# Kernel tuning notes

Hardware: AMD Instinct MI355X
Metric: run time of the kernel (lower is better)

The kernel has to match this reference:

```python
import math
import jax, jax.numpy as jnp
from jax import lax

D_MODEL = 4096
BATCH = 4
SEQ = 2048
DEPTH = 1
DEC_BATCH = 128
DEC_SEQ = 4

SSD_HEADS = 64
SSD_HEAD_DIM = 64
D_SSD = SSD_HEADS * SSD_HEAD_DIM
SSD_GROUPS = 8
SSD_STATE = 128
SSD_CONV = 4
SSD_CHUNK = 128
CONV_DIM = D_SSD + 2 * SSD_GROUPS * SSD_STATE
DT_MIN = 1e-3
DT_MAX = 1e-1
SG_CHUNK = 128
SG_GROUPS = 8
D_SG = 2048
SG_HEAD_DIM = D_SG // SG_GROUPS
IN_SPLITS = (D_SSD,
             D_SSD + CONV_DIM,
             D_SSD + CONV_DIM + SSD_HEADS,
             D_SSD + CONV_DIM + SSD_HEADS + D_SG,
             D_SSD + CONV_DIM + SSD_HEADS + 2 * D_SG,
             D_SSD + CONV_DIM + SSD_HEADS + 2 * D_SG + D_MODEL)
D_IN = D_SSD + CONV_DIM + SSD_HEADS + 2 * D_SG + 2 * D_MODEL
N_GROUPS = 8
EXPERTS_PER_GROUP = 4
N_EXPERTS = N_GROUPS * EXPERTS_PER_GROUP
D_EXPERT = 512
TOP_K = 2
ALPHA = (2 * DEPTH) ** 0.25
BETA = (8 * DEPTH) ** -0.25
LN_EPS = 1e-5
RMS_EPS = 1e-5


def layer_norm(x, g, b):
    xf = x.astype(jnp.float32)
    mu = jnp.mean(xf, -1, keepdims=True)
    var = jnp.mean(jnp.square(xf - mu), -1, keepdims=True)
    return ((xf - mu) * lax.rsqrt(var + LN_EPS)).astype(x.dtype) * g + b


def grouped_rms_norm(y, g):
    b, l, d = y.shape
    yf = y.astype(jnp.float32).reshape(b, l, SSD_GROUPS, d // SSD_GROUPS)
    yf = yf * lax.rsqrt(jnp.mean(yf * yf, -1, keepdims=True) + RMS_EPS)
    return yf.reshape(b, l, d).astype(y.dtype) * g


def causal_conv(xbc, buf, w, bias):
    l = xbc.shape[1]
    xp = jnp.concatenate([buf.astype(xbc.dtype), xbc], axis=1)
    y = bias
    for k in range(SSD_CONV):
        y = y + w[k] * xp[:, k:k + l]
    return y, xp[:, -(SSD_CONV - 1):]


def ssd_chunked(x, dt, a, bm, cm, s0):
    f32 = jnp.float32
    b, l = x.shape[:2]
    q = min(SSD_CHUNK, l)
    pad = (-l) % q
    x, dt, bm, cm = (jnp.pad(t.astype(f32), [(0, 0), (0, pad)] + [(0, 0)] * (t.ndim - 2))
                     for t in (x, dt, bm, cm))
    nc = (l + pad) // q
    hpg = SSD_HEADS // SSD_GROUPS
    x = x.reshape(b, nc, q, SSD_GROUPS, hpg, SSD_HEAD_DIM)
    dt = dt.reshape(b, nc, q, SSD_GROUPS, hpg)
    bm = bm.reshape(b, nc, q, SSD_GROUPS, SSD_STATE)
    cm = cm.reshape(b, nc, q, SSD_GROUPS, SSD_STATE)
    a_cs = jnp.cumsum(dt * a.reshape(SSD_GROUPS, hpg), axis=2)
    causal = jnp.tril(jnp.ones((q, q), dtype=bool))[:, :, None, None]
    seg = a_cs[:, :, :, None] - a_cs[:, :, None, :]
    decay = jnp.exp(jnp.where(causal, seg, -jnp.inf))
    scores = jnp.einsum('bcign,bcjgn->bcijg', cm, bm)
    y_diag = jnp.einsum('bcijgk,bcjgkp->bcigkp', scores[..., None] * decay * dt[:, :, None], x)
    to_end = jnp.exp(a_cs[:, :, -1:] - a_cs) * dt
    states = jnp.einsum('bcjgn,bcjgkp->bcgkpn', bm, x * to_end[..., None])
    chunk_decay = jnp.exp(a_cs[:, :, -1])

    def step(s, inp):
        st, dc = inp
        return s * dc[..., None, None] + st, s

    s0 = s0.astype(f32).reshape(b, SSD_GROUPS, hpg, SSD_HEAD_DIM, SSD_STATE)
    s_fin, s_prev = lax.scan(step, s0, (jnp.moveaxis(states, 1, 0), jnp.moveaxis(chunk_decay, 1, 0)))
    s_prev = jnp.moveaxis(s_prev, 0, 1)
    y_off = jnp.einsum('bcign,bcgkpn->bcigkp', cm, s_prev) * jnp.exp(a_cs)[..., None]
    y = (y_diag + y_off).reshape(b, nc * q, SSD_HEADS, SSD_HEAD_DIM)[:, :l]
    return y, s_fin.reshape(b, SSD_HEADS, SSD_HEAD_DIM, SSD_STATE)


def spatial_gating(u, v, sg_w, sg_b):
    b, l = u.shape[:2]
    pad = (-l) % SG_CHUNK
    nc = (l + pad) // SG_CHUNK
    vp = jnp.pad(v, ((0, 0), (0, pad), (0, 0))).reshape(b, nc, SG_CHUNK, SG_GROUPS, SG_HEAD_DIM)
    mixed = jnp.einsum('gij,bcjgd->bcigd', jnp.tril(sg_w), vp) + sg_b.T[:, :, None]
    return u * mixed.reshape(b, nc * SG_CHUNK, D_SG)[:, :l]


def gated_mixer(x, conv_buf, ssm_state, p):
    b, l, _ = x.shape
    h = jnp.einsum('bld,de->ble', x, p['w_in'])
    z, xbc, dt_raw, u, v, gate_ssd, gate_sg = jnp.split(h, IN_SPLITS, axis=-1)
    xbc, new_buf = causal_conv(xbc, conv_buf, p['conv_w'], p['conv_b'])
    xbc = jax.nn.silu(xbc)
    xs, bm, cm = jnp.split(xbc, [D_SSD, D_SSD + SSD_GROUPS * SSD_STATE], axis=-1)
    xs = xs.reshape(b, l, SSD_HEADS, SSD_HEAD_DIM)
    dt = jax.nn.softplus(dt_raw.astype(jnp.float32) + p['dt_bias'].astype(jnp.float32))
    a = -jnp.exp(p['a_log'].astype(jnp.float32))
    y, new_state = ssd_chunked(xs, dt, a, bm.reshape(b, l, SSD_GROUPS, SSD_STATE),
                               cm.reshape(b, l, SSD_GROUPS, SSD_STATE), ssm_state)
    y = y.astype(x.dtype) + p['d_skip'][:, None] * xs
    y_ssd = grouped_rms_norm(y.reshape(b, l, D_SSD) * jax.nn.silu(z), p['ssd_norm_g'])
    u = jax.nn.gelu(u)
    v = layer_norm(jax.nn.gelu(v), p['sg_ln_g'], p['sg_ln_b'])
    y_sg = spatial_gating(u, v, p['sg_w'], p['sg_b'])
    merged = (jax.nn.sigmoid(gate_ssd) * jnp.einsum('ble,ed->bld', y_ssd, p['p_ssd'])
              + jax.nn.sigmoid(gate_sg) * jnp.einsum('ble,ed->bld', y_sg, p['p_sg']))
    out = jnp.einsum('bld,de->ble', merged, p['w_out'])
    return out, new_buf, new_state.astype(ssm_state.dtype), v


def hier_moe(x, p):
    b, l, d = x.shape
    xf = x.reshape(b * l, d)
    t = xf.shape[0]
    g_logits = jnp.einsum('td,dg->tg', xf, p['w_router_group']).astype(jnp.float32) + p['b_router_group']
    grp = jnp.argmax(g_logits, -1)
    p_grp = jnp.take_along_axis(jax.nn.softmax(g_logits, -1), grp[:, None], -1)
    e_logits = (jnp.einsum('td,de->te', xf, p['w_router_expert']).astype(jnp.float32)
                + p['b_router_expert']).reshape(t, N_GROUPS, EXPERTS_PER_GROUP)
    e_in = jnp.take_along_axis(e_logits, grp[:, None, None], 1)[:, 0]
    top_v, top_i = lax.top_k(e_in, TOP_K)
    top_w = jax.nn.softmax(top_v, -1) * p_grp
    expert_id = grp[:, None] * EXPERTS_PER_GROUP + top_i
    gates = jnp.sum(jax.nn.one_hot(expert_id, N_EXPERTS, dtype=jnp.float32) * top_w[..., None], axis=1)
    gates = gates.astype(x.dtype)
    y = jnp.zeros_like(xf)
    for g in range(N_GROUPS):
        sl = slice(g * EXPERTS_PER_GROUP, (g + 1) * EXPERTS_PER_GROUP)
        hg = jnp.einsum('td,edf->tef', xf, p['w_gate'][sl])
        hu = jnp.einsum('td,edf->tef', xf, p['w_up'][sl])
        hh = jax.nn.silu(hg) * hu * gates[:, sl, None]
        y = y + jnp.einsum('tef,efd->td', hh, p['w_down'][sl])
    return y.reshape(b, l, d)


def decoder_layer(x, conv_buf, ssm_state, p):
    m, new_buf, new_state, v = gated_mixer(x, conv_buf, ssm_state, p)
    x = layer_norm(ALPHA * x + m, p['ln1_g'], p['ln1_b'])
    x = layer_norm(ALPHA * x + hier_moe(x, p), p['ln2_g'], p['ln2_b'])
    return x, new_buf, new_state, v


def setup_inputs(seed: int = 0) -> dict:
    key = jax.random.key(seed)
    ks = jax.random.split(key, 32)
    f32 = jnp.float32
    L = DEPTH

    def nrm(i, shape, scale):
        return jax.random.normal(ks[i], shape, f32) * scale

    dt0 = jnp.exp(jax.random.uniform(ks[0], (L, SSD_HEADS), f32, math.log(DT_MIN), math.log(DT_MAX)))
    return {
        'x_prompt': nrm(1, (BATCH, SEQ, D_MODEL), 1.0),
        'x_sample': nrm(2, (DEC_BATCH, DEC_SEQ, D_MODEL), 1.0),
        'state_ssd': nrm(3, (L, DEC_BATCH, SSD_HEADS, SSD_HEAD_DIM, SSD_STATE), 0.1),
        'state_ssd_conv': nrm(4, (L, DEC_BATCH, SSD_CONV - 1, CONV_DIM), 1.0),
        'w_in': nrm(5, (L, D_MODEL, D_IN), D_MODEL ** -0.5),
        'conv_w': nrm(6, (L, SSD_CONV, CONV_DIM), SSD_CONV ** -0.5),
        'conv_b': nrm(7, (L, CONV_DIM), 0.02),
        'dt_bias': dt0 + jnp.log(-jnp.expm1(-dt0)),
        'a_log': jnp.log(jax.random.uniform(ks[8], (L, SSD_HEADS), f32, 1.0, 16.0)),
        'd_skip': 1.0 + nrm(9, (L, SSD_HEADS), 0.1),
        'ssd_norm_g': 1.0 + nrm(10, (L, D_SSD), 0.02),
        'sg_ln_g': 1.0 + nrm(11, (L, D_SG), 0.02),
        'sg_ln_b': nrm(12, (L, D_SG), 0.02),
        'sg_w': nrm(13, (L, SG_GROUPS, SG_CHUNK, SG_CHUNK), SG_CHUNK ** -0.5),
        'sg_b': 1.0 + nrm(14, (L, SG_GROUPS, SG_CHUNK), 0.02),
        'p_ssd': nrm(15, (L, D_SSD, D_MODEL), BETA * D_SSD ** -0.5),
        'p_sg': nrm(16, (L, D_SG, D_MODEL), BETA * D_SG ** -0.5),
        'w_out': nrm(17, (L, D_MODEL, D_MODEL), BETA * D_MODEL ** -0.5),
        'ln1_g': 1.0 + nrm(18, (L, D_MODEL), 0.02),
        'ln1_b': nrm(19, (L, D_MODEL), 0.02),
        'w_router_group': nrm(20, (L, D_MODEL, N_GROUPS), D_MODEL ** -0.5),
        'b_router_group': nrm(21, (L, N_GROUPS), 0.01),
        'w_router_expert': nrm(22, (L, D_MODEL, N_EXPERTS), D_MODEL ** -0.5),
        'b_router_expert': nrm(23, (L, N_EXPERTS), 0.01),
        'w_gate': nrm(24, (L, N_EXPERTS, D_MODEL, D_EXPERT), BETA * D_MODEL ** -0.5),
        'w_up': nrm(25, (L, N_EXPERTS, D_MODEL, D_EXPERT), BETA * D_MODEL ** -0.5),
        'w_down': nrm(26, (L, N_EXPERTS, D_EXPERT, D_MODEL), BETA * D_EXPERT ** -0.5),
        'ln2_g': 1.0 + nrm(27, (L, D_MODEL), 0.02),
        'ln2_b': nrm(28, (L, D_MODEL), 0.02),
    }


def reference(x_prompt, x_sample, state_ssd, state_ssd_conv, w_in, conv_w, conv_b, dt_bias, a_log,
              d_skip, ssd_norm_g, sg_ln_g, sg_ln_b, sg_w, sg_b, p_ssd, p_sg, w_out, ln1_g, ln1_b,
              w_router_group, b_router_group, w_router_expert, b_router_expert, w_gate, w_up, w_down,
              ln2_g, ln2_b):
    st_p, buf_p, st_s, buf_s, v_s = [], [], [], [], []
    for l in range(DEPTH):
        p = dict(w_in=w_in[l], conv_w=conv_w[l], conv_b=conv_b[l], dt_bias=dt_bias[l], a_log=a_log[l],
                 d_skip=d_skip[l], ssd_norm_g=ssd_norm_g[l], sg_ln_g=sg_ln_g[l], sg_ln_b=sg_ln_b[l],
                 sg_w=sg_w[l], sg_b=sg_b[l], p_ssd=p_ssd[l], p_sg=p_sg[l], w_out=w_out[l],
                 ln1_g=ln1_g[l], ln1_b=ln1_b[l], w_router_group=w_router_group[l],
                 b_router_group=b_router_group[l], w_router_expert=w_router_expert[l],
                 b_router_expert=b_router_expert[l], w_gate=w_gate[l], w_up=w_up[l], w_down=w_down[l],
                 ln2_g=ln2_g[l], ln2_b=ln2_b[l])
        bp = x_prompt.shape[0]
        zero_buf = jnp.zeros((bp, SSD_CONV - 1, CONV_DIM), x_prompt.dtype)
        zero_state = jnp.zeros((bp, SSD_HEADS, SSD_HEAD_DIM, SSD_STATE), x_prompt.dtype)
        x_prompt, nb_p, ns_p, _ = decoder_layer(x_prompt, zero_buf, zero_state, p)
        x_sample, nb_s, ns_s, nv_s = decoder_layer(x_sample, state_ssd_conv[l], state_ssd[l], p)
        st_p.append(ns_p)
        buf_p.append(nb_p)
        st_s.append(ns_s)
        buf_s.append(nb_s)
        v_s.append(nv_s)
    ssd_state_prompt = jnp.stack(st_p)
    ssd_conv_prompt = jnp.stack(buf_p)
# ... rest of the reference not shown
```

## Files before the change

kernel.hip:

```cpp
#include <hip/hip_runtime.h>
#include <cstdio>
#include <cstdint>
namespace pg8 {
#define PG8_LAS __attribute__((address_space(3)))
typedef unsigned short bf16_t;
typedef short bf16x8 __attribute__((ext_vector_type(8)));
typedef float f32x4 __attribute__((ext_vector_type(4)));
typedef unsigned u32x4 __attribute__((ext_vector_type(4)));
typedef unsigned u32x2_f8 __attribute__((ext_vector_type(2)));
constexpr int BM = 256, BK = 64, HALF = 128, HTB = HALF * BK * 2  , STAGE_BYTES = 8 * HTB, NXCD = 8, WGM = 8;

__host__ __device__ __forceinline__ int lds_byte(int r, int c) { const int st = (r >> 4) * 2 + (c >> 5), rr = r & 15, cc = c & 31, ob = rr * 64 + cc * 2; return st * 1024 + (ob ^ (((ob >> 9) & 1) << 5)); }
__host__ __device__ __forceinline__ void stage_rc(int b, int& R, int& C) { const int st = b / 1024, sb = b % 1024, swz = sb ^ (((sb >> 9) & 1) << 5); R = (st >> 1) * 16 + swz / 64; C = (st & 1) * 32 + (swz % 64) / 2; }
__host__ __device__ __forceinline__ int perm32(int rho) { const int n = rho >> 4, i = rho & 15; return 8 * (i >> 2) + 4 * n + (i & 3); }

struct Unit { int pm, pn; };
struct Gemm { const bf16_t* A; const bf16_t* Bt; int M, N, K; const unsigned* sA = nullptr; const unsigned* sB = nullptr; };

struct StaticOrder {
    int nM, nN, nwg, G, c;
    __host__ __device__ void init(int M, int N, int G_, int c_) { nM = M / BM; nN = N / BM; nwg = nM * nN; G = G_; c = c_; }
    __host__ __device__ bool next(int i, Unit& u) const { return at((long)i * G + c, u); }
    __host__ __device__ bool at(long L, Unit& u) const {
        if (L >= nwg) return false;
        int wgid = (int)L; { const int q = nwg / NXCD, r = nwg % NXCD, xcd = wgid % NXCD, off = wgid / NXCD; wgid = (xcd < r ? xcd * (q + 1) : r * (q + 1) + (xcd - r) * q) + off; }
        const int nig = WGM * nN, gid = wgid / nig, fm = gid * WGM, gsz = (nM - fm) < WGM ? (nM - fm) : WGM;
        u.pm = fm + ((wgid % nig) % gsz); u.pn = (wgid % nig) / gsz; return true;
    }
    __device__ __forceinline__ void a_ready(const Unit&) const {}
    __device__ __forceinline__ void done(const Unit&) const {}
};

struct SelOrder {
    int kind, c;
    __host__ __device__ void init(int, int, int c_, int kind_) { kind = kind_; c = c_; }
    __host__ __device__ bool next(int i, Unit& u) const {
        const int x = c & 7, lc = c >> 3; const bool big = x < 2;
        const int sz0 = big ? 8 : 6, sz1 = big ? 21 : 18, sz2 = big ? 3 : 8;
        const int cn0 = kind ? 0 : 8, cn1 = kind ? 11 : 2, cn2 = kind ? (big ? 13 : 9) : (big ? 1 : 3);
        const int cls = lc < sz0 ? 0 : (lc < sz0 + sz1 ? 1 : 2), lin = lc - (cls == 0 ? 0 : (cls == 1 ? sz0 : sz0 + sz1)), mycn = cls == 0 ? cn0 : (cls == 1 ? cn1 : cn2);
        if (i >= mycn) return false;
        int s = lin + sz0 * (cn0 < i ? cn0 : i) + sz1 * (cn1 < i ? cn1 : i) + sz2 * (cn2 < i ? cn2 : i);
        if (cls > 0 && cn0 > i) s += sz0;
        if (cls > 1 && cn1 > i) s += sz1;
        StaticOrder S; S.init(34 * BM, (kind ? 56 : 25) * BM, 256, c);
        const int nrx = S.nwg / NXCD + (x < S.nwg % NXCD ? 1 : 0), nex = kind ? 32 : 2;
        if (s < nrx) { S.at((long)s * NXCD + x, u); const int j = u.pn; u.pn = kind ? (j < 16 ? j : (j < 24 ? j + 24 : j + 32)) : (j < 24 ? j + 16 : 88); return true; }
        const int e = nex * x + (s - nrx);
        u.pm = kind ? (e >> 3) : 32 + (e >> 3); u.pn = 48 + (e & 7); return true;
    }
    __device__ __forceinline__ void a_ready(const Unit&) const {}
    __device__ __forceinline__ void done(const Unit&) const {}
};
typedef float f32x2_cv __attribute__((ext_vector_type(2))); typedef __bf16 bf16x2_cv __attribute__((ext_vector_type(2)));
__device__ __forceinline__ unsigned cvt_pk_bf16(float lo, float hi) { const f32x2_cv v = {lo, hi}; const bf16x2_cv b = __builtin_convertvector(v, bf16x2_cv); return __builtin_bit_cast(unsigned, b); }
__device__ __forceinline__ int e8m0_of(float am) { const int eb = (int)((__builtin_bit_cast(unsigned, am) >> 23) & 0xffu) - 7; return eb < 1 ? 1 : eb; }
__device__ __forceinline__ float e8m0_inv(int byte) { return __builtin_bit_cast(float, (unsigned)(254 - byte) << 23); }
__device__ __forceinline__ unsigned pk4_fp8(float a, float b, float c, float d) { int w = __builtin_amdgcn_cvt_pk_fp8_f32(a, b, 0, false); w = __builtin_amdgcn_cvt_pk_fp8_f32(c, d, w, true); return (unsigned)w; }
constexpr int T_ROWS = 8704, T_PROMPT = 8192, LDH = 22784;
constexpr int C_Z = 0, C_XBC = 4096, C_U = 10240, C_V = 12288, C_G1 = 14336, C_G2 = 18432, C_DT = 22528;
constexpr float ALPHA_DN = 1.189207115002721f;

__device__ __forceinline__ float sigm(float a) { return __builtin_amdgcn_rcpf(1.0f + __builtin_amdgcn_exp2f(-1.4426950408889634f * a)); }
__device__ __forceinline__ float bflo(unsigned w) { return __builtin_bit_cast(float, w << 16); }
__device__ __forceinline__ float bfhi(unsigned w) { return __builtin_bit_cast(float, w & 0xffff0000u); }

struct EpiIn {
    static constexpr bool PERM = true, AFTER_DRAIN = false, MIDK = false;
    bf16_t* H; float* dtb; const float* dt_bias; unsigned char* G8;
    __device__ __forceinline__ void operator()(const f32x4 (&acc)[2][2][4][2], const Unit& u, int wr, int wc, int fr, int fq) const {
        const int pn = u.pn, row0 = u.pm * BM + wr * 64 + fr;
        if (pn >= 88) {
            if (wc < 2) {
                const int c0 = wc * 32 + 8 * fq;
                const f32x4 b0 = *(const f32x4*)(dt_bias + c0), b1 = *(const f32x4*)(dt_bias + c0 + 4);
#pragma unroll
                for (int ai = 0; ai < 2; ++ai)
#pragma unroll
                    for (int m = 0; m < 4; ++m) {
                        f32x4 v0 = acc[ai][0][m][0] + b0, v1 = acc[ai][0][m][1] + b1;
#pragma unroll
                        for (int j = 0; j < 4; ++j) { v0[j] = v0[j] > 20.f ? v0[j] : log1pf(expf(v0[j])); v1[j] = v1[j] > 20.f ? v1[j] : log1pf(expf(v1[j])); }
                        float* o = dtb + (size_t)(row0 + ai * HALF + m * 16) * 64 + c0;
                        *(f32x4*)o = v0; *(f32x4*)(o + 4) = v1;
                    }
            }
            return;
        }
        if (pn >= 56) {
            unsigned char* gp = G8 + (size_t)row0 * 8192 + (size_t)((pn - 56) >> 4) * 4096 + ((pn - 56) & 15) * 256 + (wc * 4 + fq) * 16;
#pragma unroll
            for (int ai = 0; ai < 2; ++ai)
#pragma unroll
                for (int m = 0; m < 4; ++m) { u32x4 w;
#pragma unroll
                    for (int bj = 0; bj < 2; ++bj)
#pragma unroll
                        for (int n = 0; n < 2; ++n) { unsigned d = 0u;
#pragma unroll
                            for (int j = 0; j < 4; ++j) d = __builtin_amdgcn_cvt_pk_u8_f32(fmaxf(sigm(acc[ai][bj][m][n][j]) * 255.0f, 1.0f), j, d);
                            w[bj * 2 + n] = d; }
// ... 59 lines not shown
                am = fmaxf(am, __shfl_xor(am, 16)); am = fmaxf(am, __shfl_xor(am, 32)); rmax[ai * 4 + m] = am;
                asm volatile("" ::: "memory"); }
        const int lr = wr * 64 + (int)(rrow & 15u);
        if (fq == 0) {
#pragma unroll
            for (int i = 0; i < 8; ++i) X[(lr + (i >> 2) * HALF + (i & 3) * 16) * 4 + wc] = rmax[i]; }
        asm volatile("s_waitcnt lgkmcnt(0)" ::: "memory"); __builtin_amdgcn_s_barrier(); asm volatile("" ::: "memory");
        unsigned sw[2] = {0u, 0u};
#pragma unroll
        for (int ai = 0; ai < 2; ++ai)
#pragma unroll
            for (int m = 0; m < 4; ++m) { const unsigned row = rrow + (unsigned)(ai * HALF + m * 16);
                const f32x4 x4 = *(const PG8_LAS f32x4*)(X + (lr + ai * HALF + m * 16) * 4);
                const int sb = e8m0_of(fmaxf(fmaxf(x4[0], x4[1]), fmaxf(x4[2], x4[3]))); const float inv = e8m0_inv(sb); sw[ai] |= (unsigned)sb << (8 * m);
#pragma unroll
                for (int bj = 0; bj < 2; ++bj) { const f32x4 v0 = acc[ai][bj][m][0] * inv, v1 = acc[ai][bj][m][1] * inv;
                    *(u32x2_f8*)(O + (size_t)row * 4096 + cc + bj * HALF) = (u32x2_f8){pk4_fp8(v0[0], v0[1], v0[2], v0[3]), pk4_fp8(v1[0], v1[1], v1[2], v1[3])}; } }
        if (wc == 0 && fq == 0) { unsigned* sp = SA + ((size_t)(u.pm * 16 + u.pn) * 2 + wr) * 32 + (rrow & 15u); sp[0] = sw[0]; sp[16] = sw[1]; }
    }
};

struct EpiRes {
    static constexpr bool PERM = true, AFTER_DRAIN = false, MIDK = false;
    const bf16_t* xb; bf16_t* R;
    __device__ __forceinline__ void operator()(const f32x4 (&acc)[2][2][4][2], const Unit& u, int wr, int wc, int fr, int fq) const {
        const int row0 = u.pm * BM + wr * 64 + fr, col0 = u.pn * BM + wc * 32 + 8 * fq;
#pragma unroll
        for (int ai = 0; ai < 2; ++ai)
#pragma unroll
            for (int m = 0; m < 4; ++m) { const size_t off = (size_t)(row0 + ai * HALF + m * 16) * 4096 + col0;
#pragma unroll
                for (int bj = 0; bj < 2; ++bj) { const u32x4 x = *(const u32x4*)(xb + off + bj * HALF);
                    const f32x4 v0 = (f32x4){bflo(x.x), bfhi(x.x), bflo(x.y), bfhi(x.y)} * ALPHA_DN + acc[ai][bj][m][0], v1 = (f32x4){bflo(x.z), bfhi(x.z), bflo(x.w), bfhi(x.w)} * ALPHA_DN + acc[ai][bj][m][1];
                    u32x4 w; w.x = cvt_pk_bf16(v0[0], v0[1]); w.y = cvt_pk_bf16(v0[2], v0[3]); w.z = cvt_pk_bf16(v1[0], v1[1]); w.w = cvt_pk_bf16(v1[2], v1[3]);
                    *(u32x4*)(R + off + bj * HALF) = w; } }
    }
};

struct EpiGU {
    static constexpr bool PERM = true, AFTER_DRAIN = false, MIDK = false;
    const float* gws; unsigned char* Hm;
    __device__ __forceinline__ void operator()(const f32x4 (&acc)[2][2][4][2], const Unit& u, int wr, int wc, int fr, int fq) const {
        const int pnl = u.pn & 15, el = pnl >> 2, row0 = u.pm * BM + wr * 64 + fr, col0 = pnl * 128 + wc * 32 + 8 * fq;
#pragma unroll
        for (int ai = 0; ai < 2; ++ai)
#pragma unroll
            for (int m = 0; m < 4; ++m) { const size_t row = (size_t)(row0 + ai * HALF + m * 16); const float gw = gws[row * 4 + el];
                f32x4 v0, v1;
#pragma unroll
                for (int j = 0; j < 4; ++j) { const float g0 = acc[ai][0][m][0][j], g1 = acc[ai][0][m][1][j];
                    v0[j] = g0 * sigm(g0) * acc[ai][1][m][0][j] * gw; v1[j] = g1 * sigm(g1) * acc[ai][1][m][1][j] * gw; }
                int w0 = __builtin_amdgcn_cvt_pk_bf8_f32(v0[0], v0[1], 0, false); w0 = __builtin_amdgcn_cvt_pk_bf8_f32(v0[2], v0[3], w0, true);
                int w1 = __builtin_amdgcn_cvt_pk_bf8_f32(v1[0], v1[1], 0, false); w1 = __builtin_amdgcn_cvt_pk_bf8_f32(v1[2], v1[3], w1, true);
                *(u32x2_f8*)(Hm + row * 2048 + col0) = (u32x2_f8){(unsigned)w0, (unsigned)w1}; }
    }
};

struct EpiDown {
    static constexpr bool PERM = true, AFTER_DRAIN = false, MIDK = false;
    const int* tokmap; const bf16_t* x1; bf16_t* R2;
    __device__ __forceinline__ void operator()(const f32x4 (&acc)[2][2][4][2], const Unit& u, int wr, int wc, int fr, int fq) const {
        const int pnl = u.pn & 15, row0 = u.pm * BM + wr * 64 + fr, col0 = pnl * BM + wc * 32 + 8 * fq;
        int tok[8];
#pragma unroll
        for (int i = 0; i < 8; ++i) tok[i] = tokmap[row0 + (i >> 2) * HALF + (i & 3) * 16];
#pragma unroll
        for (int ai = 0; ai < 2; ++ai)
#pragma unroll
            for (int m = 0; m < 4; ++m) { const int tk = tok[ai * 4 + m];
                if (tk >= 0) { const bf16_t* xr = x1 + (size_t)tk * 4096 + col0; bf16_t* rp = R2 + (size_t)tk * 4096 + col0;
                    const u32x4 xa = *(const u32x4*)xr, xb = *(const u32x4*)(xr + HALF);
#pragma unroll
                    for (int bj = 0; bj < 2; ++bj) { const u32x4 x = bj ? xb : xa;
                        const f32x4 v0 = (f32x4){bflo(x.x), bfhi(x.x), bflo(x.y), bfhi(x.y)} * ALPHA_DN + acc[ai][bj][m][0], v1 = (f32x4){bflo(x.z), bfhi(x.z), bflo(x.w), bfhi(x.w)} * ALPHA_DN + acc[ai][bj][m][1];
                        u32x4 w; w.x = cvt_pk_bf16(v0[0], v0[1]); w.y = cvt_pk_bf16(v0[2], v0[3]); w.z = cvt_pk_bf16(v1[0], v1[1]); w.w = cvt_pk_bf16(v1[2], v1[3]);
                        *(u32x4*)(rp + bj * HALF) = w; } } }
    }
};

struct MoeOrder {
    int tb[9]; int G, c;
    __device__ __forceinline__ void init(const unsigned* cnt, int G_, int c_) { G = G_; c = c_; tb[0] = 0;
#pragma unroll
        for (int g = 0; g < 8; ++g) tb[g + 1] = tb[g] + (int)((__builtin_amdgcn_readfirstlane(cnt[g]) + 255u) >> 8); }
    __device__ __forceinline__ bool next(int i, Unit& u) const {
        const int L = i * G + c; if (L >= tb[8] * 16) return false;
        const int rt = L >> 4, pnl = L & 15; int g = 0;
#pragma unroll
        for (int k = 1; k < 8; ++k) g += (rt >= tb[k]) ? 1 : 0;
        u.pm = rt; u.pn = g * 16 + pnl; return true;
    }
    __device__ __forceinline__ void a_ready(const Unit&) const {}
    __device__ __forceinline__ void done(const Unit&) const {}
};
typedef int i32x4_f8 __attribute__((ext_vector_type(4))); typedef int i32x8_f8 __attribute__((ext_vector_type(8)));
__device__ __forceinline__ i32x8_f8 cat8(const bf16x8 a, const bf16x8 b) { return __builtin_shufflevector(__builtin_bit_cast(i32x4_f8, a), __builtin_bit_cast(i32x4_f8, b), 0, 1, 2, 3, 4, 5, 6, 7); }
template <int OA, int OB, int BFMT> __device__ __forceinline__ f32x4 mfma8(const i32x8_f8 a, const i32x8_f8 b, const f32x4 c, int sa, int sb) { return __builtin_amdgcn_mfma_scale_f32_16x16x128_f8f6f4(a, b, c, 0, BFMT, OA, sa, OB, sb); }
template <class Epi, class Sched, bool ALIGN_EPI = false, bool SP2 = false, int F8 = 0>
__device__ __forceinline__ void gemm_phase(PG8_LAS unsigned char* lds, const Gemm g, const Sched& S, const Epi& E) {
    const int tid = threadIdx.x, wid = __builtin_amdgcn_readfirstlane(tid >> 6), lane = tid & 63, wr = wid >> 2, wc = wid & 3, fr = lane & 15, fq = lane >> 4;
    const int K = g.K, nt = K / BK;
    unsigned voffA[2], voffB[2];
#pragma unroll
    for (int i = 0; i < 2; ++i) { int R, C; stage_rc(tid * 16 + i * 8192, R, C); const int Rb = Epi::PERM ? ((R & ~31) + perm32(R & 31)) : R;
        voffA[i] = (unsigned)(R * K + C) * 2u; voffB[i] = (unsigned)(Rb * K + C) * 2u; }
    const size_t kstep = (size_t)(BK * 2);
    const size_t hstep = (size_t)HALF * K * 2;
    const size_t tstep = 2 * hstep;
    const unsigned ldsw = (unsigned)wid * 1024u;
    const int aoff = lds_byte(wr * 64 + fr, fq * 8), boff = lds_byte(wc * 32 + fr, fq * 8);
#define PG8_SA(b, h) (((b) * 2 + (h)) * HTB)
#define PG8_SB(b, h) ((4 + (b) * 2 + (h)) * HTB)
#define PG8_STAGE(bufoff, gbase, voff) do { _Pragma("unroll") for (int _i = 0; _i < 2; ++_i) { unsigned _vo = (voff)[_i]; if constexpr (F8 != 0) asm volatile("" : "+v"(_vo)); \
        __builtin_amdgcn_global_load_lds((const unsigned*)((const char*)(gbase) + _vo), (PG8_LAS unsigned*)(lds + (bufoff) + ldsw + _i * 8192), 16, 0, 0); } } while (0)
#define PG8_LDA(dst, b, h) do { _Pragma("unroll") for (int m = 0; m < 4; ++m) _Pragma("unroll") for (int k = 0; k < 2; ++k) dst[m][k] = *(const PG8_LAS bf16x8*)(lds + PG8_SA(b, h) + aoff + m * 2048 + k * 1024); } while (0)
#define PG8_LDB(dst, b, h) do { _Pragma("unroll") for (int n = 0; n < 2; ++n) _Pragma("unroll") for (int k = 0; k < 2; ++k) dst[n][k] = *(const PG8_LAS bf16x8*)(lds + PG8_SB(b, h) + boff + n * 2048 + k * 1024); } while (0)
#define PG8_M8(ai, bj, m, n, At, Bt) acc[ai][bj][m][n] = mfma8<(bj) * 2 + (n), (m), (F8 == 2 ? 1 : 0)>(cat8(Bt[n][0], Bt[n][1]), cat8(At[m][0], At[m][1]), acc[ai][bj][m][n], (int)sBk, (int)sAc[ai])
#define PG8_MMA(ai, bj, At, Bt) do { __builtin_amdgcn_s_setprio(1); if constexpr (F8 != 0) { PG8_M8(ai, bj, 0, 0, At, Bt); PG8_M8(ai, bj, 0, 1, At, Bt); PG8_M8(ai, bj, 1, 0, At, Bt); PG8_M8(ai, bj, 1, 1, At, Bt); \
        PG8_M8(ai, bj, 2, 0, At, Bt); PG8_M8(ai, bj, 2, 1, At, Bt); PG8_M8(ai, bj, 3, 0, At, Bt); PG8_M8(ai, bj, 3, 1, At, Bt); } else { \
        _Pragma("unroll") for (int m = 0; m < 4; ++m) _Pragma("unroll") for (int n = 0; n < 2; ++n) _Pragma("unroll") for (int k = 0; k < 2; ++k) \
        acc[ai][bj][m][n] = __builtin_amdgcn_mfma_f32_16x16x32_bf16(Bt[n][k], At[m][k], acc[ai][bj][m][n], 0, 0, 0); } __builtin_amdgcn_s_setprio(0); } while (0)
#define PG8_WAIT_V(n) asm volatile("s_waitcnt vmcnt(" #n ")" ::: "memory")
#define PG8_WAIT_L(n) asm volatile("s_waitcnt lgkmcnt(" #n ")" ::: "memory")
#define PG8_BAR __builtin_amdgcn_s_barrier()
#define PG8_SCHED __builtin_amdgcn_sched_barrier(0)
    Unit cur, nxt; int ui = 0;
    if (!S.next(0, cur)) return;
    f32x4 acc[2][2][4][2];
#pragma unroll
    for (int a = 0; a < 2; ++a)
#pragma unroll
        for (int b = 0; b < 2; ++b)
#pragma unroll
            for (int m = 0; m < 4; ++m)
#pragma unroll
                for (int n = 0; n < 2; ++n) acc[a][b][m][n] = (f32x4){0.f, 0.f, 0.f, 0.f};
    bf16x8 At[4][2], B0[2][2], B1[2][2];
    const char* cA = (const char*)g.A + (size_t)cur.pm * tstep; const char* cB = (const char*)g.Bt + (size_t)cur.pn * tstep;
    const char* cS = nullptr; const char* nS = nullptr; unsigned sBk = 0, sBx = 0, sBy = 0, sAc[2] = {0, 0};
    const unsigned soff = (unsigned)(wc * 128 + lane * 2) * 4u, saoff = (unsigned)(wr * 32 + fr) * 4u;
    const size_t sstep = (size_t)(nt >> 1) * 2048;
    if constexpr (F8 != 0) { cS = (const char*)g.sB + (size_t)cur.pn * sstep; sBx = *(const unsigned*)(cS + soff); sBy = *(const unsigned*)(cS + soff + 4); }
    if constexpr (F8 == 1) { const char* sa = (const char*)g.sA + (size_t)cur.pm * 256; sAc[0] = *(const unsigned*)(sa + saoff); sAc[1] = *(const unsigned*)(sa + saoff + 64); }
    if constexpr (F8 == 2) { sAc[0] = 0x7f7f7f7fu; sAc[1] = 0x7f7f7f7fu; }
    const char* cSA = nullptr; const char* nSA = nullptr; unsigned sAn[2] = {0, 0}; const size_t sastep = (size_t)(nt >> 1) * 256;
    if constexpr (F8 == 3) { cSA = (const char*)g.sA + (size_t)cur.pm * sastep; sAc[0] = *(const unsigned*)(cSA + saoff); sAc[1] = *(const unsigned*)(cSA + saoff + 64); }
    S.a_ready(cur);
// ... 69 lines not shown
                    for (int n = 0; n < 2; ++n) acc[a][b][m][n] = (f32x4){0.f, 0.f, 0.f, 0.f};
        cur = nxt; cA = nA; cB = nB; ++ui;
        if constexpr (F8 != 0) cS = nS;
        if constexpr (F8 == 3) cSA = nSA;
        if constexpr (F8 == 1) { const char* sa = (const char*)g.sA + (size_t)cur.pm * 256; sAc[0] = *(const unsigned*)(sa + saoff); sAc[1] = *(const unsigned*)(sa + saoff + 64); }
        if constexpr (ALIGN_EPI) { if (wr == 1) PG8_BAR; }
    }
    PG8_WAIT_V(0);
    if constexpr (!ALIGN_EPI) { if (wr == 0) PG8_BAR; }
    PG8_BAR;
    if constexpr (Epi::AFTER_DRAIN) { E.fused(acc, cur, wr, wc, fr, fq, lds, wid, lane); S.done(cur); }
#undef PG8_SA
#undef PG8_SB
#undef PG8_STAGE
#undef PG8_LDA
#undef PG8_LDB
#undef PG8_MMA
#undef PG8_M8
#undef PG8_WAIT_V
#undef PG8_WAIT_L
#undef PG8_BAR
#undef PG8_SCHED
}
}
constexpr int NWAVES = 8, NTHR = 512;
constexpr int T = 8704, TP = 8192, DM = 4096, LDH = pg8::LDH;
constexpr int C_Z = pg8::C_Z, C_XBC = pg8::C_XBC, C_U = pg8::C_U, C_V = pg8::C_V, C_G1 = pg8::C_G1, C_G2 = pg8::C_G2;
constexpr int XG_ROWS = 10752;
constexpr float LN_EPS = 1e-5f, RMS_EPS = 1e-5f;
constexpr size_t MiB = 1u << 20;
constexpr size_t WS_CTL = 0, CTL_ZERO_BYTES = 64 * 1024;
constexpr size_t WS_WIN = 1 * MiB;
constexpr size_t WS_WP = WS_WIN + 178 * MiB;
constexpr size_t WS_WOUT = WS_WP + 48 * MiB;
constexpr size_t WS_WGU = WS_WOUT + 32 * MiB;
constexpr size_t WS_WDN = WS_WGU + 256 * MiB;
constexpr size_t WS_XB = WS_WDN + 128 * MiB;
constexpr size_t WS_H = WS_XB + 68 * MiB;
constexpr size_t WS_XG = WS_H, WS_HM = WS_H + 96 * MiB;
constexpr size_t WS_SBGU = WS_WGU + 128 * MiB, WS_SBDN = WS_WGU + 132 * MiB, WS_SAXG = WS_WGU + 134 * MiB;
constexpr size_t WS_DT = WS_H + 379 * MiB;
constexpr size_t WS_YRAW = WS_DT + 3 * MiB;
constexpr size_t WS_X8 = WS_YRAW, WS_W8 = WS_YRAW + 34 * MiB, WS_SB8 = WS_YRAW + 123 * MiB, WS_SA8 = WS_YRAW + 126 * MiB;
constexpr size_t WS_YCAT = WS_YRAW + 136 * MiB;
constexpr size_t WS_MRG = WS_YCAT + 102 * MiB;
constexpr size_t WS_R1 = WS_MRG + 68 * MiB;
constexpr size_t WS_SMALL = WS_R1 + 136 * MiB;
constexpr size_t WS_WRF = WS_SMALL + 1 * MiB;
constexpr size_t WS_G8 = WS_WRF + 1 * MiB;
constexpr size_t WS_END = WS_G8 + 68 * MiB;
constexpr size_t SM_GRP = 0, SM_RANK = 65536, SM_GW = 131072, SM_TOK = 327680, SM_GWS = 393216;
constexpr int CW_CNT = 64;
constexpr int CW_BAR = 4096;
constexpr int RING_BYTES = 131072, MISC_OFF = 139264 + 320  , LDS_BYTES = 147456;

#define GAS __attribute__((address_space(1)))
#define LAS __attribute__((address_space(3)))
typedef unsigned short bf16;
typedef unsigned v4u __attribute__((ext_vector_type(4)));
typedef unsigned v2u __attribute__((ext_vector_type(2)));
typedef float f32x4 __attribute__((ext_vector_type(4)));
typedef GAS unsigned gu32;
#define RLX_AGENT __ATOMIC_RELAXED, __HIP_MEMORY_SCOPE_AGENT
#define LDS_WAIT() asm volatile("s_waitcnt lgkmcnt(0)" ::: "memory")
#define VM_WAIT() asm volatile("s_waitcnt vmcnt(0)" ::: "memory")
typedef float f32x2_pk __attribute__((ext_vector_type(2))); typedef __bf16 bf16x2_pk __attribute__((ext_vector_type(2)));
__device__ __forceinline__ unsigned pk2(float lo, float hi) { const f32x2_pk v = {lo, hi}; const bf16x2_pk b = __builtin_convertvector(v, bf16x2_pk); return __builtin_bit_cast(unsigned, b); }
__device__ __forceinline__ unsigned f2bf(float f) { return pk2(f, 0.f) & 0xffffu; }
__device__ __forceinline__ float bflo(unsigned w) { return __builtin_bit_cast(float, w << 16); }
__device__ __forceinline__ float bfhi(unsigned w) { return __builtin_bit_cast(float, w & 0xffff0000u); }
__device__ __forceinline__ float wave_sum(float v) {
#pragma unroll
    for (int o = 1; o < 64; o <<= 1) v += __shfl_xor(v, o);
    return v;
}
__device__ __forceinline__ float sigmf(float a) { return 1.0f / (1.0f + __expf(-a)); }
#define XB_TMO      128
#define XB_XCNT(j)  (256  + 64 * (j))
#define XB_XSUB(j)  (1280 + 64 * (j))
#define XB_XGEN(j)  (2304 + 64 * (j))
#define XB_TOP      3328
#define XB_TOPGEN   3392
#define XCD_BAR_WORDS 3456
#define XB_SPIN_CAP (1u << 18)

__device__ __forceinline__ unsigned xb_ld(unsigned* p)              { return __hip_atomic_load(p, __ATOMIC_RELAXED, __HIP_MEMORY_SCOPE_AGENT); }
__device__ __forceinline__ unsigned xb_add(unsigned* p, unsigned v) { return __hip_atomic_fetch_add(p, v, __ATOMIC_RELAXED, __HIP_MEMORY_SCOPE_AGENT); }
__device__ __forceinline__ unsigned xb_xcc_id() { return (unsigned)__builtin_amdgcn_s_getreg((3 << 11) | 20) & 0xFu; }
#define XB_SPIN(cond, bar) do { unsigned _sp = 0; while (cond) { __builtin_amdgcn_s_sleep(1); \
    if ((++_sp & 255u) == 0u) { if (xb_ld(&(bar)[XB_TMO])) break; if (_sp > XB_SPIN_CAP) { atomicAdd(&(bar)[XB_TMO], 1u); break; } } } } while (0)

struct XcdBarrier {
    unsigned* bar; unsigned x;
    volatile LAS unsigned* st;
};

__device__ __forceinline__ XcdBarrier xcd_barrier_post(unsigned* bar, volatile LAS unsigned* st) {
    XcdBarrier b; b.bar = bar; b.x = xb_xcc_id(); b.st = st;
    if (threadIdx.x == 0) (void)xb_add(&bar[XB_XCNT(b.x)], 1u);
    return b;
}
__device__ __forceinline__ void xcd_barrier_complete(unsigned* bar, unsigned x, unsigned& nloc, unsigned& nx) {
    const unsigned G = gridDim.x * gridDim.y * gridDim.z;
    unsigned sum, cnt, mine, sp = 0u;
    for (;;) {
        sum = 0u; cnt = 0u; mine = 0u;
// ... 703 lines not shown
    const float rstd = 1.f / sqrtf(wave_sum(s2) * (1.f / 4096.f) + LN_EPS);
#pragma unroll
    for (int j = 0; j < 8; ++j) { const int c = (lane + 64 * j) * 8;
        const f32x4 g0 = *(const f32x4*)(g + c), g1 = *(const f32x4*)(g + c + 4), b0 = *(const f32x4*)(b + c), b1 = *(const f32x4*)(b + c + 4);
        f32x4 o0, o1;
#pragma unroll
        for (int i = 0; i < 4; ++i) { o0[i] = v[8 * j + i] * rstd * g0[i] + b0[i]; o1[i] = v[8 * j + 4 + i] * rstd * g1[i] + b1[i]; }
        *(f32x4*)(out + (size_t)row * 4096 + c) = o0; *(f32x4*)(out + (size_t)row * 4096 + c + 4) = o1; }
}
constexpr int NPH = 12;

struct Args { const float* in[29]; float* out; unsigned char* ws; int ph_lo, ph_hi; };
constexpr size_t O_Y = 0, O_STP = 35651584, O_CVP = 37748736, O_STS = 37822464, O_CVS = 104931328, O_VS = 107290624, O_END = 108339200;

__global__ void __launch_bounds__(NTHR, 2) mk_fwd(Args args) {
    extern __shared__ __attribute__((aligned(16))) unsigned char lds_raw[];
    LAS unsigned char* lds = (LAS unsigned char*)lds_raw;
    volatile LAS unsigned* MISC = (volatile LAS unsigned*)(lds + MISC_OFF);
    const int tid = threadIdx.x, lane = tid & 63, wave = __builtin_amdgcn_readfirstlane(tid >> 6);
    const int G = gridDim.x, bx = blockIdx.x, gw = bx * NWAVES + wave, NGW = G * NWAVES;
    unsigned char* ws = args.ws;
    unsigned* ctl = (unsigned*)(ws + WS_CTL);
    const int lo = args.ph_lo, hi = args.ph_hi;
    for (int u = tid; u < (LDS_BYTES - RING_BYTES) / 4; u += NTHR) ((LAS unsigned*)(lds + RING_BYTES))[u] = 0u;
    __syncthreads();
    XcdBarrier bar; bar.bar = ctl + CW_BAR; bar.x = 0; bar.st = nullptr;
    if (hi - lo > 1) bar = xcd_barrier_post(ctl + CW_BAR, MISC + 8);
#ifndef PH_MASK
#define PH_MASK 0xFFF
#endif
#define IN(k) (((PH_MASK >> (k)) & 1) && lo <= (k) && (k) < hi)
#define SEAM(k) do { if (IN(k) && IN((k) + 1)) xcd_barrier(bar); } while (0)

    bf16* Wt_in = (bf16*)(ws + WS_WIN); bf16* Wt_p = (bf16*)(ws + WS_WP); bf16* Wt_out = (bf16*)(ws + WS_WOUT); bf16* Wt_gu = (bf16*)(ws + WS_WGU); bf16* Wt_dn = (bf16*)(ws + WS_WDN);
    bf16* xb = (bf16*)(ws + WS_XB); bf16* H = (bf16*)(ws + WS_H); float* dtb = (float*)(ws + WS_DT); bf16* yraw = (bf16*)(ws + WS_YRAW); bf16* ycat = (bf16*)(ws + WS_YCAT);
    bf16* mrg = (bf16*)(ws + WS_MRG); bf16* r1b = (bf16*)(ws + WS_R1); bf16* xbcc = (bf16*)(ws + WS_R1); bf16* r2b = (bf16*)(ws + WS_YRAW); bf16* x1lo = (bf16*)(ws + WS_YRAW);
    unsigned char* xg = ws + WS_XG; unsigned char* Hm = ws + WS_HM;
    int* t_grp = (int*)(ws + WS_SMALL + SM_GRP); int* t_rank = (int*)(ws + WS_SMALL + SM_RANK); float* t_gw = (float*)(ws + WS_SMALL + SM_GW);
    int* t_tok = (int*)(ws + WS_SMALL + SM_TOK); float* t_gws = (float*)(ws + WS_SMALL + SM_GWS);
    unsigned* cnt = ctl + CW_CNT;
    float* out = args.out;

    const bool tailconv = (G == 256);
    constexpr int MOE_ITEMS = 3 * 32 * 512, MOE_SPLIT = 30720;
    if (IN(0)) {
        P0Args a{args.in[4], args.in[15], args.in[16], args.in[17], args.in[24], args.in[25], args.in[26], args.in[0], args.in[1], Wt_in, Wt_p, Wt_out, Wt_gu, Wt_dn, xb, args.in[20], args.in[22], (v4u*)(ws + WS_WRF), ws + WS_X8, ws + WS_W8, ws + WS_SB8, ws + WS_SA8, ws + WS_WGU, ws + WS_WDN, ws + WS_SBGU, ws + WS_SBDN, ws + WS_WOUT, ws + WS_WOUT + 16 * MiB, ws + WS_WP, ws + WS_WP + 24 * MiB};
        for (int rep = 0; rep < REP_P0; ++rep) p0_convert(a, lds, gw, NGW, wave, lane, !tailconv);
    }
    SEAM(0);
    if (IN(1)) {
        pg8::EpiIn E{H, dtb, args.in[7], (unsigned char*)(ws + WS_G8)};
        { pg8::Gemm g{xb, Wt_in, T, 22784, 4096}; pg8::SelOrder S; S.init(T, G, bx, 0);
          pg8::gemm_phase<pg8::EpiIn, pg8::SelOrder, true, true, 0>(lds, g, S, E); }
        { pg8::Gemm g{(const bf16*)(ws + WS_X8), (const bf16*)(ws + WS_W8), T, 22784, 2048, (const unsigned*)(ws + WS_SA8), (const unsigned*)(ws + WS_SB8)}; pg8::SelOrder S; S.init(T, G, bx, 1);
          pg8::gemm_phase<pg8::EpiIn, pg8::SelOrder, true, true, 1>(lds, g, S, E); }
    }
    SEAM(1);
    if (IN(2)) for (int rep = 0; rep < REP_P2; ++rep) p2_conv(H, args.in[3], args.in[5], args.in[6], xbcc, out + O_CVP, out + O_CVS, (size_t)bx * NTHR + tid, (size_t)G * NTHR);
    SEAM(2);
    if (IN(3)) {
        { const int u = bx, b = u >> 6, h = u & 63;
          const SmpArgs sm{args.in[2], out + O_STS, args.in[8], args.in[9], bx, 1};
          ssd_chunk_unit(xbcc, dtb, b, h, -__expf(args.in[8][h]), args.in[9][h], yraw, out + O_STP + (size_t)u * 8192, lds, tid, sm); }
        for (int row = gw; row < T; row += NGW) vln_row(H, args.in[11], args.in[12], out + O_VS, row, lane);
    }
    SEAM(3);
    if (IN(4)) {
        for (int rep = 0; rep < REP_P4; ++rep) {
        unsigned char* ycat8 = ws + WS_YCAT; unsigned char* say = ws + WS_YCAT + 60 * MiB;
        for (int row = gw; row < T; row += NGW) ssdnorm_row(yraw, H, args.in[10], ycat8, say, row, lane);
        for (int u = bx; u < 512; u += G) sgu_unit(H, args.in[13], args.in[14], ycat8, say, (u >> 3) * 128, u & 7, lds, tid);
        for (int it = gw; it < (T - TP) * 4; it += NGW) sgu_item(H, args.in[13], args.in[14], ycat8, say, TP + (it >> 2), it & 3, lane); }
    }
    SEAM(4);
    if (IN(5)) {
        pg8::Gemm g{(const bf16*)(ws + WS_YCAT), (const bf16*)(ws + WS_WP), T, 4096, 3072, (const unsigned*)(ws + WS_YCAT + 60 * MiB), (const unsigned*)(ws + WS_WP + 24 * MiB)}; pg8::StaticOrder S; S.init(T, 4096, G, bx);
        pg8::EpiMerge E{(const unsigned char*)(ws + WS_G8), ws + WS_MRG, 32, (LAS float*)(lds + RING_BYTES), (unsigned*)(ws + WS_MRG + 40 * MiB)};
        pg8::gemm_phase<pg8::EpiMerge, pg8::StaticOrder, true, true, 3>(lds, g, S, E);
        if (tailconv && bx >= 32) { P0Args a{args.in[4], args.in[15], args.in[16], args.in[17], args.in[24], args.in[25], args.in[26], args.in[0], args.in[1], Wt_in, Wt_p, Wt_out, Wt_gu, Wt_dn, xb, args.in[20], args.in[22], (v4u*)(ws + WS_WRF), nullptr, nullptr, nullptr, nullptr, ws + WS_WGU, ws + WS_WDN, ws + WS_SBGU, ws + WS_SBDN, ws + WS_WOUT, ws + WS_WOUT + 16 * MiB, ws + WS_WP, ws + WS_WP + 24 * MiB};
            conv_wout(a, lds, (bx - 32) * NWAVES + wave, 224 * NWAVES, wave, lane);
            conv_moe(a, lds, 0, MOE_SPLIT, (bx - 32) * NWAVES + wave, 224 * NWAVES, wave, lane); }
    }
    SEAM(5);
    if (IN(6)) {
        pg8::Gemm g{(const bf16*)(ws + WS_MRG), (const bf16*)(ws + WS_WOUT), T, 4096, 2048, (const unsigned*)(ws + WS_MRG + 40 * MiB), (const unsigned*)(ws + WS_WOUT + 16 * MiB)}; pg8::StaticOrder S; S.init(T, 4096, G, bx);
        pg8::EpiRes E{xb, r1b};
        pg8::gemm_phase<pg8::EpiRes, pg8::StaticOrder, true, true, 3>(lds, g, S, E);
        if (tailconv && bx >= 32) { P0Args a{args.in[4], args.in[15], args.in[16], args.in[17], args.in[24], args.in[25], args.in[26], args.in[0], args.in[1], Wt_in, Wt_p, Wt_out, Wt_gu, Wt_dn, xb, args.in[20], args.in[22], (v4u*)(ws + WS_WRF), nullptr, nullptr, nullptr, nullptr, ws + WS_WGU, ws + WS_WDN, ws + WS_SBGU, ws + WS_SBDN, ws + WS_WOUT, ws + WS_WOUT + 16 * MiB, ws + WS_WP, ws + WS_WP + 24 * MiB};
            conv_moe(a, lds, MOE_SPLIT, MOE_ITEMS, (bx - 32) * NWAVES + wave, 224 * NWAVES, wave, lane); }
    }
    SEAM(6);
    if (IN(7)) {
        P7Args a{r1b, x1lo, xb, args.in[18], args.in[19], args.in[21], args.in[23], (const v4u*)(ws + WS_WRF), cnt, t_grp, t_rank, t_gw};
        for (int blk = bx; blk < 256; blk += G) {
            const int rb0 = blk * 34;
            for (int r = wave; r < 34; r += NWAVES) ln1_row(a, rb0 + r, lane);
            __syncthreads();
            if (wave < 3) router_tile(a, rb0 + 16 * wave, wave < 2 ? 16 : 2, (LAS float*)(lds + wave * 4096), lane);
            __syncthreads();
        }
    }
    SEAM(7);
    if (IN(8)) p8_sort(xb, cnt, t_grp, t_rank, t_gw, xg, ws + WS_SAXG, t_tok, t_gws, gw, NGW, lane);
    SEAM(8);
    if (IN(9)) {
        pg8::Gemm g{(const bf16*)xg, (const bf16*)(ws + WS_WGU), XG_ROWS, 8 * 4096, 2048, (const unsigned*)(ws + WS_SAXG), (const unsigned*)(ws + WS_SBGU)}; pg8::MoeOrder S; S.init(cnt, G, bx);
        pg8::EpiGU E{t_gws, Hm};
        for (int rep = 0; rep < REP_P9; ++rep) pg8::gemm_phase<pg8::EpiGU, pg8::MoeOrder, true, true, 1>(lds, g, S, E);
    }
    SEAM(9);
    if (IN(10)) {
        pg8::Gemm g{(const bf16*)Hm, (const bf16*)(ws + WS_WDN), XG_ROWS, 8 * 4096, 1024, nullptr, (const unsigned*)(ws + WS_SBDN)}; pg8::MoeOrder S; S.init(cnt, G, bx);
        pg8::EpiDown E{t_tok, xb, r2b};
        for (int rep = 0; rep < REP_P10; ++rep) pg8::gemm_phase<pg8::EpiDown, pg8::MoeOrder, true, true, 2>(lds, g, S, E);
    }
    SEAM(10);
    if (IN(11)) for (int rep = 0; rep < REP_P11; ++rep) { for (int row = gw; row < T; row += NGW) ln2_row(r2b, args.in[27], args.in[28], out + O_Y, row, lane); }
#undef IN
#undef SEAM
}

#ifndef MK_ONE_LAUNCH
#define MK_ONE_LAUNCH 1
#endif
extern "C" void kernel_launch(void* const* d_in, const int* in_sizes, int n_in, void* d_out, int out_size, void* d_ws, size_t ws_size, hipStream_t stream) {
    static int grid = 0;
    if (grid == 0) {
        if (n_in != 29 || (size_t)out_size != O_END || ws_size < WS_END) { fprintf(stderr, "kernel_launch: unexpected shapes (n_in %d out %d ws %zu need %zu); nothing launched\n", n_in, out_size, ws_size, (size_t)WS_END); grid = -1; return; }
        int dev = 0, cus = 0, per_cu = 0;
        if (hipGetDevice(&dev) != hipSuccess || hipDeviceGetAttribute(&cus, hipDeviceAttributeMultiprocessorCount, dev) != hipSuccess) { grid = -1; return; }
        if (hipFuncSetAttribute((const void*)mk_fwd, hipFuncAttributeMaxDynamicSharedMemorySize, LDS_BYTES) != hipSuccess) { fprintf(stderr, "kernel_launch: hipFuncSetAttribute failed\n"); grid = -1; return; }
        if (hipOccupancyMaxActiveBlocksPerMultiprocessor(&per_cu, (const void*)mk_fwd, NTHR, LDS_BYTES) != hipSuccess || per_cu < 1) { fprintf(stderr, "kernel_launch: occupancy query says %d\n", per_cu); }
        (void)hipGetLastError();
        grid = cus;
        if (grid != 256) { fprintf(stderr, "kernel_launch: built for a 256-CU device (got %d CUs); nothing launched\n", cus); grid = -1; return; }
    }
    if (grid < 0) return;
    if (hipMemsetAsync((char*)d_ws + WS_CTL, 0, CTL_ZERO_BYTES, stream) != hipSuccess) return;
    Args a{};
    for (int i = 0; i < 29; ++i) a.in[i] = (const float*)d_in[i];
    a.out = (float*)d_out; a.ws = (unsigned char*)d_ws;
#if MK_ONE_LAUNCH
    a.ph_lo = 0; a.ph_hi = NPH;
    hipLaunchKernelGGL(mk_fwd, dim3(grid), dim3(NTHR), LDS_BYTES, stream, a);
#else
    for (int k = 0; k < NPH; ++k) { a.ph_lo = k; a.ph_hi = k + 1; hipLaunchKernelGGL(mk_fwd, dim3(grid), dim3(NTHR), LDS_BYTES, stream, a); }
#endif
}
```

Baseline: 2.646 ms.

## Replace grid barrier between MoE gate-up and down GEMMs with per-row-tile readiness flags

Removes the grid-wide seam between the expert gate/up GEMM and the down GEMM. Each gate/up tile now stores its output with agent-scope atomic stores and bumps a per-row-tile counter, and each down tile spin-waits until its row tile reaches 128 completions before starting. The down phase's work start is rotated so its tiles line up with the tail of the gate/up schedule. The SelOrder tile scheduler is also simplified from a hand-balanced per-XCD class assignment to a plain linear order, with a rotated start for the second input-projection GEMM. The risks are spin-wait stalls, deadlock if producers are not resident (there is a bounded spin escape), a correct result only if the readiness counters are zeroed each call, and worse load balance from the simpler scheduler.

```diff
diff --git a/kernel.hip b/kernel.hip
--- a/kernel.hip
+++ b/kernel.hip
@@ -20,9 +20,8 @@
 struct StaticOrder {
     int nM, nN, nwg, G, c;
     __host__ __device__ void init(int M, int N, int G_, int c_) { nM = M / BM; nN = N / BM; nwg = nM * nN; G = G_; c = c_; }
-    __host__ __device__ bool next(int i, Unit& u) const { return at((long)i * G + c, u); }
-    __host__ __device__ bool at(long L, Unit& u) const {
-        if (L >= nwg) return false;
+    __host__ __device__ bool next(int i, Unit& u) const {
+        const long L = (long)i * G + c; if (L >= nwg) return false;
         int wgid = (int)L; { const int q = nwg / NXCD, r = nwg % NXCD, xcd = wgid % NXCD, off = wgid / NXCD; wgid = (xcd < r ? xcd * (q + 1) : r * (q + 1) + (xcd - r) * q) + off; }
         const int nig = WGM * nN, gid = wgid / nig, fm = gid * WGM, gsz = (nM - fm) < WGM ? (nM - fm) : WGM;
         u.pm = fm + ((wgid % nig) % gsz); u.pn = (wgid % nig) / gsz; return true;
@@ -32,21 +31,12 @@
 };
 
 struct SelOrder {
-    int kind, c;
-    __host__ __device__ void init(int, int, int c_, int kind_) { kind = kind_; c = c_; }
+    StaticOrder S; int kind, nrect, G, c;
+    __host__ __device__ void init(int M, int G_, int c_, int kind_) { kind = kind_; G = G_; c = c_; S.init(M, (kind_ ? 56 : 25) * BM, G_, c_); nrect = S.nwg; }
     __host__ __device__ bool next(int i, Unit& u) const {
-        const int x = c & 7, lc = c >> 3; const bool big = x < 2;
-        const int sz0 = big ? 8 : 6, sz1 = big ? 21 : 18, sz2 = big ? 3 : 8;
-        const int cn0 = kind ? 0 : 8, cn1 = kind ? 11 : 2, cn2 = kind ? (big ? 13 : 9) : (big ? 1 : 3);
-        const int cls = lc < sz0 ? 0 : (lc < sz0 + sz1 ? 1 : 2), lin = lc - (cls == 0 ? 0 : (cls == 1 ? sz0 : sz0 + sz1)), mycn = cls == 0 ? cn0 : (cls == 1 ? cn1 : cn2);
-        if (i >= mycn) return false;
-        int s = lin + sz0 * (cn0 < i ? cn0 : i) + sz1 * (cn1 < i ? cn1 : i) + sz2 * (cn2 < i ? cn2 : i);
-        if (cls > 0 && cn0 > i) s += sz0;
-        if (cls > 1 && cn1 > i) s += sz1;
-        StaticOrder S; S.init(34 * BM, (kind ? 56 : 25) * BM, 256, c);
-        const int nrx = S.nwg / NXCD + (x < S.nwg % NXCD ? 1 : 0), nex = kind ? 32 : 2;
-        if (s < nrx) { S.at((long)s * NXCD + x, u); const int j = u.pn; u.pn = kind ? (j < 16 ? j : (j < 24 ? j + 24 : j + 32)) : (j < 24 ? j + 16 : 88); return true; }
-        const int e = nex * x + (s - nrx);
+        const int L = i * G + c;
+        if (L < nrect) { S.next(i, u); const int j = u.pn; u.pn = kind ? (j < 16 ? j : (j < 24 ? j + 24 : j + 32)) : (j < 24 ? j + 16 : 88); return true; }
+        const int e = L - nrect; if (e >= (kind ? 256 : 16)) return false;
         u.pm = kind ? (e >> 3) : 32 + (e >> 3); u.pn = 48 + (e & 7); return true;
     }
     __device__ __forceinline__ void a_ready(const Unit&) const {}
@@ -212,7 +202,7 @@
                     v0[j] = g0 * sigm(g0) * acc[ai][1][m][0][j] * gw; v1[j] = g1 * sigm(g1) * acc[ai][1][m][1][j] * gw; }
                 int w0 = __builtin_amdgcn_cvt_pk_bf8_f32(v0[0], v0[1], 0, false); w0 = __builtin_amdgcn_cvt_pk_bf8_f32(v0[2], v0[3], w0, true);
                 int w1 = __builtin_amdgcn_cvt_pk_bf8_f32(v1[0], v1[1], 0, false); w1 = __builtin_amdgcn_cvt_pk_bf8_f32(v1[2], v1[3], w1, true);
-                *(u32x2_f8*)(Hm + row * 2048 + col0) = (u32x2_f8){(unsigned)w0, (unsigned)w1}; }
+                __hip_atomic_store((__attribute__((address_space(1))) unsigned long long*)(Hm + row * 2048 + col0), ((unsigned long long)(unsigned)w1 << 32) | (unsigned)w0, __ATOMIC_RELAXED, __HIP_MEMORY_SCOPE_AGENT); }
     }
 };
 
@@ -238,11 +228,13 @@
     }
 };
 
-struct MoeOrder {
-    int tb[9]; int G, c;
-    __device__ __forceinline__ void init(const unsigned* cnt, int G_, int c_) { G = G_; c = c_; tb[0] = 0;
-#pragma unroll
-        for (int g = 0; g < 8; ++g) tb[g + 1] = tb[g] + (int)((__builtin_amdgcn_readfirstlane(cnt[g]) + 255u) >> 8); }
+typedef __attribute__((address_space(1))) unsigned pg8_gu32;
+template <int ROLE> struct MoeOrderT {
+    int tb[9]; int G, c; unsigned* rdy;
+    __device__ __forceinline__ void init(const unsigned* cnt, int G_, int c_, unsigned* rdy_ = nullptr) { G = G_; rdy = rdy_; tb[0] = 0;
+#pragma unroll
+        for (int g = 0; g < 8; ++g) tb[g + 1] = tb[g] + (int)((__builtin_amdgcn_readfirstlane(cnt[g]) + 255u) >> 8);
+        c = ROLE == 2 ? (c_ - (tb[8] * 16) % G_ + G_) % G_ : c_; }
     __device__ __forceinline__ bool next(int i, Unit& u) const {
         const int L = i * G + c; if (L >= tb[8] * 16) return false;
         const int rt = L >> 4, pnl = L & 15; int g = 0;
@@ -250,9 +242,17 @@
         for (int k = 1; k < 8; ++k) g += (rt >= tb[k]) ? 1 : 0;
         u.pm = rt; u.pn = g * 16 + pnl; return true;
     }
-    __device__ __forceinline__ void a_ready(const Unit&) const {}
-    __device__ __forceinline__ void done(const Unit&) const {}
+    __device__ __forceinline__ void a_ready(const Unit& u) const {
+        if constexpr (ROLE == 2) { pg8_gu32* w = (pg8_gu32*)(rdy + u.pm * 16); unsigned spins = 0;
+            while ((unsigned)__builtin_amdgcn_readfirstlane(__hip_atomic_load(w, __ATOMIC_RELAXED, __HIP_MEMORY_SCOPE_AGENT)) < 128u) { __builtin_amdgcn_s_sleep(1); if (++spins > (1u << 22)) break; }
+            __builtin_amdgcn_fence(__ATOMIC_ACQUIRE, "agent"); }
+    }
+    __device__ __forceinline__ void done(const Unit& u) const {
+        if constexpr (ROLE == 1) { asm volatile("s_waitcnt vmcnt(0)" ::: "memory");
+            if ((threadIdx.x & 63) == 0) __hip_atomic_fetch_add((pg8_gu32*)(rdy + u.pm * 16), 1u, __ATOMIC_RELAXED, __HIP_MEMORY_SCOPE_AGENT); }
+    }
 };
+typedef MoeOrderT<0> MoeOrder;
 typedef int i32x4_f8 __attribute__((ext_vector_type(4))); typedef int i32x8_f8 __attribute__((ext_vector_type(8)));
 __device__ __forceinline__ i32x8_f8 cat8(const bf16x8 a, const bf16x8 b) { return __builtin_shufflevector(__builtin_bit_cast(i32x4_f8, a), __builtin_bit_cast(i32x4_f8, b), 0, 1, 2, 3, 4, 5, 6, 7); }
 template <int OA, int OB, int BFMT> __device__ __forceinline__ f32x4 mfma8(const i32x8_f8 a, const i32x8_f8 b, const f32x4 c, int sa, int sb) { return __builtin_amdgcn_mfma_scale_f32_16x16x128_f8f6f4(a, b, c, 0, BFMT, OA, sa, OB, sb); }
@@ -428,6 +428,7 @@
 constexpr size_t SM_GRP = 0, SM_RANK = 65536, SM_GW = 131072, SM_TOK = 327680, SM_GWS = 393216;
 constexpr int CW_CNT = 64;
 constexpr int CW_BAR = 4096;
+constexpr int CW_RDY = 1024;
 constexpr int RING_BYTES = 131072, MISC_OFF = 139264 + 320  , LDS_BYTES = 147456;
 
 #define GAS __attribute__((address_space(1)))
@@ -1237,7 +1238,7 @@
         pg8::EpiIn E{H, dtb, args.in[7], (unsigned char*)(ws + WS_G8)};
         { pg8::Gemm g{xb, Wt_in, T, 22784, 4096}; pg8::SelOrder S; S.init(T, G, bx, 0);
           pg8::gemm_phase<pg8::EpiIn, pg8::SelOrder, true, true, 0>(lds, g, S, E); }
-        { pg8::Gemm g{(const bf16*)(ws + WS_X8), (const bf16*)(ws + WS_W8), T, 22784, 2048, (const unsigned*)(ws + WS_SA8), (const unsigned*)(ws + WS_SB8)}; pg8::SelOrder S; S.init(T, G, bx, 1);
+        { pg8::Gemm g{(const bf16*)(ws + WS_X8), (const bf16*)(ws + WS_W8), T, 22784, 2048, (const unsigned*)(ws + WS_SA8), (const unsigned*)(ws + WS_SB8)}; pg8::SelOrder S; S.init(T, G, (bx + 144) % G, 1);
           pg8::gemm_phase<pg8::EpiIn, pg8::SelOrder, true, true, 1>(lds, g, S, E); }
     }
     SEAM(1);
@@ -1289,15 +1290,14 @@
     if (IN(8)) p8_sort(xb, cnt, t_grp, t_rank, t_gw, xg, ws + WS_SAXG, t_tok, t_gws, gw, NGW, lane);
     SEAM(8);
     if (IN(9)) {
-        pg8::Gemm g{(const bf16*)xg, (const bf16*)(ws + WS_WGU), XG_ROWS, 8 * 4096, 2048, (const unsigned*)(ws + WS_SAXG), (const unsigned*)(ws + WS_SBGU)}; pg8::MoeOrder S; S.init(cnt, G, bx);
+        pg8::Gemm g{(const bf16*)xg, (const bf16*)(ws + WS_WGU), XG_ROWS, 8 * 4096, 2048, (const unsigned*)(ws + WS_SAXG), (const unsigned*)(ws + WS_SBGU)}; pg8::MoeOrderT<1> S; S.init(cnt, G, bx, ctl + CW_RDY);
         pg8::EpiGU E{t_gws, Hm};
-        for (int rep = 0; rep < REP_P9; ++rep) pg8::gemm_phase<pg8::EpiGU, pg8::MoeOrder, true, true, 1>(lds, g, S, E);
-    }
-    SEAM(9);
+        for (int rep = 0; rep < REP_P9; ++rep) pg8::gemm_phase<pg8::EpiGU, pg8::MoeOrderT<1>, true, true, 1>(lds, g, S, E);
+    }
     if (IN(10)) {
-        pg8::Gemm g{(const bf16*)Hm, (const bf16*)(ws + WS_WDN), XG_ROWS, 8 * 4096, 1024, nullptr, (const unsigned*)(ws + WS_SBDN)}; pg8::MoeOrder S; S.init(cnt, G, bx);
+        pg8::Gemm g{(const bf16*)Hm, (const bf16*)(ws + WS_WDN), XG_ROWS, 8 * 4096, 1024, nullptr, (const unsigned*)(ws + WS_SBDN)}; pg8::MoeOrderT<2> S; S.init(cnt, G, bx, ctl + CW_RDY);
         pg8::EpiDown E{t_tok, xb, r2b};
-        for (int rep = 0; rep < REP_P10; ++rep) pg8::gemm_phase<pg8::EpiDown, pg8::MoeOrder, true, true, 2>(lds, g, S, E);
+        for (int rep = 0; rep < REP_P10; ++rep) pg8::gemm_phase<pg8::EpiDown, pg8::MoeOrderT<2>, true, true, 2>(lds, g, S, E);
     }
     SEAM(10);
     if (IN(11)) for (int rep = 0; rep < REP_P11; ++rep) { for (int row = gw; row < T; row += NGW) ln2_row(r2b, args.in[27], args.in[28], out + O_Y, row, lane); }
```

After: 2.615 ms. About the same (-1.2%).
